# Kernel optimization log

Measured on AMD Instinct MI355X. Metric: run time of the kernel, lower is better.

The kernel has to match this reference:

```python
import math
import jax, jax.numpy as jnp
from jax import lax
import numpy as np

D_MODEL = 1024
BATCH = 16
SEQ = 4096
DEPTH = 4

MIX_WIDTH = D_MODEL
GMLP_GROUPS = 4
GMLP_GROUP_DIM = 128
GMLP_CHUNK = 128
GMLP_WIDTH = GMLP_GROUPS * GMLP_GROUP_DIM
GDN_HEADS = 4
GDN_HEAD_DIM = 128
GDN_WIDTH = GDN_HEADS * GDN_HEAD_DIM
GDN_CHUNK = 64
GDN_CONV = 4
DIFF_HEADS = 4
DIFF_QK_DIM = 64
DIFF_V_DIM = 2 * DIFF_QK_DIM
DIFF_WIDTH = DIFF_HEADS * DIFF_V_DIM
DSA_HEADS = 4
DSA_HEAD_DIM = 128
DSA_WIDTH = DSA_HEADS * DSA_HEAD_DIM
IDX_HEADS = 8
IDX_DIM = 64
IDX_TOPK_MAX = 256
Q_BLOCK = 128
REL_BUCKETS = 32
REL_MAX_DIST = 128
N_BIAS_HEADS = DIFF_HEADS + DSA_HEADS
D_FF = 2816
FFN_CONV = 3
EPS = 1e-6

EVEN_SIZES = (GMLP_WIDTH, GMLP_WIDTH, 3 * GDN_WIDTH, GDN_HEADS, GDN_HEADS, GDN_WIDTH)
ODD_SIZES = (DIFF_HEADS * 2 * DIFF_QK_DIM, DIFF_HEADS * 2 * DIFF_QK_DIM, DIFF_WIDTH,
             DSA_WIDTH, DSA_HEAD_DIM, DSA_HEAD_DIM, IDX_HEADS * IDX_DIM, IDX_DIM, IDX_HEADS)
EVEN_IN = sum(EVEN_SIZES)
ODD_IN = sum(ODD_SIZES)
N_EVEN = (DEPTH + 1) // 2
N_ODD = DEPTH // 2


def split_cols(t, sizes):
    return jnp.split(t, [int(s) for s in np.cumsum(sizes)[:-1]], axis=-1)


def rms_norm(x, g=None):
    xf = x.astype(jnp.float32)
    y = xf * lax.rsqrt(jnp.mean(xf * xf, axis=-1, keepdims=True) + EPS)
    if g is not None:
        y = y * g.astype(jnp.float32)
    return y.astype(x.dtype)


def layer_norm_plain(x):
    xf = x.astype(jnp.float32)
    xc = xf - jnp.mean(xf, axis=-1, keepdims=True)
    return (xc * lax.rsqrt(jnp.mean(xc * xc, axis=-1, keepdims=True) + EPS)).astype(x.dtype)


def l2_normalize(x):
    return x * lax.rsqrt(jnp.sum(x * x, axis=-1, keepdims=True) + EPS)


def causal_depthwise_conv(x, w):
    width, L = w.shape[0], x.shape[1]
    xp = jnp.pad(x, ((0, 0), (width - 1, 0), (0, 0)))
    out = xp[:, 0:L] * w[0]
    for j in range(1, width):
        out = out + xp[:, j:j + L] * w[j]
    return out


def rel_bucket(dist):
    exact = REL_BUCKETS // 2
    n = jnp.maximum(dist, 0)
    nf = jnp.maximum(n, exact).astype(jnp.float32)
    far = exact + (jnp.log(nf / exact) / math.log(REL_MAX_DIST / exact) * (REL_BUCKETS - exact)).astype(jnp.int32)
    return jnp.where(n < exact, n, jnp.minimum(far, REL_BUCKETS - 1))


def chunked_gmlp(u, v, w_s, b_s):
    B, L, _ = u.shape
    n = L // GMLP_CHUNK
    shp = (B, n, GMLP_CHUNK, GMLP_GROUPS, GMLP_GROUP_DIM)
    v = layer_norm_plain(v.reshape(shp))
    causal = jnp.tril(jnp.ones((GMLP_CHUNK, GMLP_CHUNK), dtype=bool))
    w = jnp.where(causal[None], w_s, 0.0)
    mixed = jnp.einsum('gts,bnsgc->bntgc', w, v) + b_s.T[None, None, :, :, None]
    return (u.reshape(shp) * mixed).reshape(B, L, GMLP_WIDTH)


def gated_delta_rule(q, k, v, beta, g):
    B, L, H, dk = q.shape
    dv = v.shape[-1]
    C = GDN_CHUNK
    n = L // C
    q = l2_normalize(q) * (dk ** -0.5)
    k = l2_normalize(k)

    def chunks(t):
        return jnp.moveaxis(t.reshape((B, n, C, H) + t.shape[3:]), 3, 1)

    q, k, v, beta, g = chunks(q), chunks(k), chunks(v), chunks(beta), chunks(g)
    g = jnp.cumsum(g, axis=-1)
    k_beta = k * beta[..., None]
    v_beta = v * beta[..., None]
    incl = jnp.tril(jnp.ones((C, C), dtype=bool))
    strict = jnp.tril(jnp.ones((C, C), dtype=bool), -1)
    decay = jnp.exp(jnp.where(incl, g[..., :, None] - g[..., None, :], -jnp.inf))
    lower = jnp.where(strict, jnp.einsum('bhnid,bhnjd->bhnij', k_beta, k) * decay, 0.0)
    eye = jnp.eye(C, dtype=q.dtype)
    t_inv = lax.linalg.triangular_solve(lower + eye, jnp.broadcast_to(eye, lower.shape),
                                        left_side=True, lower=True, unit_diagonal=True)
    u = t_inv @ v_beta
    w = t_inv @ (k_beta * jnp.exp(g)[..., None])
    intra = jnp.where(incl, jnp.einsum('bhnid,bhnjd->bhnij', q, k) * decay, 0.0)

    def step(state, inp):
        q_c, k_c, u_c, w_c, g_c, a_c = inp
        v_new = u_c - w_c @ state
        out = (q_c * jnp.exp(g_c)[..., None]) @ state + a_c @ v_new
        g_last = g_c[..., -1:]
        state = state * jnp.exp(g_last)[..., None] + jnp.einsum(
            'bhck,bhcv->bhkv', k_c * jnp.exp(g_last - g_c)[..., None], v_new)
        return state, out

    xs = tuple(jnp.moveaxis(t, 2, 0) for t in (q, k, u, w, g, intra))
    state0 = jnp.zeros((B, H, dk, dv), q.dtype)
    _, out = lax.scan(step, state0, xs)
    return jnp.transpose(out, (1, 0, 3, 2, 4)).reshape(B, L, H, dv)


def even_mixer(h, w_in, w_out, w_s, b_s, conv_w, a_log, dt_bias, out_norm_g):
    B, L, _ = h.shape
    u, v, qkv, b_raw, a_raw, z = split_cols(h @ w_in, EVEN_SIZES)
    y_a = chunked_gmlp(jax.nn.gelu(u), jax.nn.gelu(v), w_s, b_s)
    qkv = jax.nn.silu(causal_depthwise_conv(qkv, conv_w))
    q, k, vv = [t.reshape(B, L, GDN_HEADS, GDN_HEAD_DIM).astype(jnp.float32) for t in jnp.split(qkv, 3, axis=-1)]
    beta = jax.nn.sigmoid(b_raw.astype(jnp.float32))
    g = -jnp.exp(a_log.astype(jnp.float32)) * jax.nn.softplus(a_raw.astype(jnp.float32) + dt_bias.astype(jnp.float32))
    o = gated_delta_rule(q, k, vv, beta, g).astype(h.dtype)
    o = rms_norm(o, out_norm_g) * jax.nn.silu(z.reshape(B, L, GDN_HEADS, GDN_HEAD_DIM))
    y = jnp.concatenate([y_a, o.reshape(B, L, GDN_WIDTH)], axis=-1)
    return y @ w_out


def diff_attention(q, k, v, lam, bias_tab, sub_g, lambda_init):
    B, L, H, _, d = q.shape
    nb = L // Q_BLOCK
    k_pos = jnp.arange(L, dtype=jnp.int32)
    q_blocks = jnp.moveaxis(q.reshape(B, nb, Q_BLOCK, H, 2, d), 1, 0)

    def one_block(args):
        q_blk, blk = args
        q_pos = blk * Q_BLOCK + jnp.arange(Q_BLOCK, dtype=jnp.int32)
        dist = q_pos[:, None] - k_pos[None, :]
        bias = jnp.moveaxis(bias_tab[rel_bucket(dist)], -1, 0).astype(jnp.float32)
        logits = jnp.einsum('bqhmd,bkhmd->bhmqk', q_blk, k).astype(jnp.float32) * (d ** -0.5) + bias[None, :, None]
        logits = jnp.where(dist >= 0, logits, -jnp.inf)
        probs = jax.nn.softmax(logits, axis=-1)
        weights = probs[:, :, 0] - lam * probs[:, :, 1]
        return jnp.einsum('bhqk,bkhe->bqhe', weights.astype(v.dtype), v)

    out = lax.map(one_block, (q_blocks, jnp.arange(nb, dtype=jnp.int32)))
    out = jnp.moveaxis(out, 0, 1).reshape(B, L, H, v.shape[-1])
    return rms_norm(out, sub_g) * (1.0 - lambda_init)


def dsa_attention(q, k, v, q_idx, k_idx, w_idx, bias_tab):
    B, L, H, d = q.shape
    nb = L // Q_BLOCK
    top_k = min(IDX_TOPK_MAX, L // 4)
    k_pos = jnp.arange(L, dtype=jnp.int32)
    gather = jax.vmap(lambda t, i: t[i])

    def blocks(t):
        return jnp.moveaxis(t.reshape((B, nb, Q_BLOCK) + t.shape[2:]), 1, 0)

    def one_block(args):
        q_blk, qi_blk, wi_blk, blk = args
        q_pos = blk * Q_BLOCK + jnp.arange(Q_BLOCK, dtype=jnp.int32)
        s = jnp.einsum('bqhd,bkd->bqhk', qi_blk, k_idx).astype(jnp.float32) * (IDX_DIM ** -0.5)
        index = jnp.einsum('bqh,bqhk->bqk', wi_blk.astype(jnp.float32), jax.nn.relu(s))
        index = jnp.where(k_pos[None, :] <= q_pos[:, None], index, -jnp.inf)
        _, sel = lax.top_k(index, top_k)
        valid = sel <= q_pos[None, :, None]
        k_sel = gather(k, sel)
        v_sel = gather(v, sel)
        bias = jnp.moveaxis(bias_tab[rel_bucket(q_pos[None, :, None] - sel)], -1, 1).astype(jnp.float32)
        logits = jnp.einsum('bqhd,bqkd->bhqk', q_blk, k_sel).astype(jnp.float32) * (d ** -0.5) + bias
        logits = jnp.where(valid[:, None], logits, -jnp.inf)
        probs = jax.nn.softmax(logits, axis=-1)
        return jnp.einsum('bhqk,bqkd->bqhd', probs.astype(v.dtype), v_sel)

    out = lax.map(one_block, (blocks(q), blocks(q_idx), blocks(w_idx), jnp.arange(nb, dtype=jnp.int32)))
    return jnp.moveaxis(out, 0, 1).reshape(B, L, H * d)


def odd_mixer(h, w_in, w_out, diff_q_g, diff_k_g, diff_lam, diff_sub_g, dsa_q_g, dsa_k_g, rel_bias, lambda_init):
    B, L, _ = h.shape
    dq, dk, dv, sq, sk, sv, iq, ik, iw = split_cols(h @ w_in, ODD_SIZES)
    dq = rms_norm(dq.reshape(B, L, DIFF_HEADS, 2, DIFF_QK_DIM), diff_q_g)
    dk = rms_norm(dk.reshape(B, L, DIFF_HEADS, 2, DIFF_QK_DIM), diff_k_g)
    dv = dv.reshape(B, L, DIFF_HEADS, DIFF_V_DIM)
    lf = diff_lam.astype(jnp.float32)
    lam = jnp.exp(jnp.sum(lf[0] * lf[1])) - jnp.exp(jnp.sum(lf[2] * lf[3])) + lambda_init
    y_c = diff_attention(dq, dk, dv, lam, rel_bias[:, :DIFF_HEADS], diff_sub_g, lambda_init).reshape(B, L, DIFF_WIDTH)
    sq = rms_norm(sq.reshape(B, L, DSA_HEADS, DSA_HEAD_DIM), dsa_q_g)
    sk = rms_norm(sk, dsa_k_g)
    iq = iq.reshape(B, L, IDX_HEADS, IDX_DIM)
    iw = iw * (IDX_HEADS ** -0.5)
    y_d = dsa_attention(sq, sk, sv, iq, ik, iw, rel_bias[:, DIFF_HEADS:])
    y = jnp.concatenate([y_c, y_d], axis=-1)
    return y @ w_out


def conv_ffn(h, w_up, conv_w, conv_b, w_down):
    up = causal_depthwise_conv(h @ w_up, conv_w) + conv_b
    gate, val = jnp.split(up, 2, axis=-1)
    return (jax.nn.silu(gate) * val) @ w_down


def setup_inputs(seed: int = 0) -> dict:
    key = jax.random.key(seed)
    ks = iter(jax.random.split(key, 32))

    def nrm(shape, scale):
        return jax.random.normal(next(ks), shape, jnp.float32) * scale

    def gain(shape):
        return 1.0 + nrm(shape, 0.02)

    out_scale = (2 * DEPTH) ** -0.5
    dt = jnp.exp(jax.random.uniform(next(ks), (N_EVEN, GDN_HEADS), jnp.float32, math.log(1e-3), math.log(1e-1)))
    a_init = jax.random.uniform(next(ks), (N_EVEN, GDN_HEADS), jnp.float32, 1.0, 16.0)
    return {
        'x': nrm((BATCH, SEQ, D_MODEL), 1.0),
        'rel_bias': nrm((REL_BUCKETS, N_BIAS_HEADS), 0.5),
        'mix_norm_g': gain((DEPTH, D_MODEL)),
        'ev_w_in': nrm((N_EVEN, D_MODEL, EVEN_IN), D_MODEL ** -0.5),
        'ev_w_out': nrm((N_EVEN, MIX_WIDTH, D_MODEL), MIX_WIDTH ** -0.5 * out_scale),
        'gmlp_w_s': nrm((N_EVEN, GMLP_GROUPS, GMLP_CHUNK, GMLP_CHUNK), GMLP_CHUNK ** -0.5),
        'gmlp_b_s': 1.0 + nrm((N_EVEN, GMLP_GROUPS, GMLP_CHUNK), 0.1),
        'gdn_conv_w': nrm((N_EVEN, GDN_CONV, 3 * GDN_WIDTH), GDN_CONV ** -0.5),
        'gdn_a_log': jnp.log(a_init),
        'gdn_dt_bias': dt + jnp.log(-jnp.expm1(-dt)),
# ... rest of the reference not shown
```

## Files before the change

### kernel.hip

```cpp
#include <hip/hip_runtime.h>
#include <hip/hip_cooperative_groups.h>
#include <cstdio>
namespace cg = cooperative_groups;

#define LAS __attribute__((address_space(3)))
typedef _Float16 h16;
typedef _Float16 h16x2 __attribute__((ext_vector_type(2)));
typedef _Float16 h16x4 __attribute__((ext_vector_type(4)));
typedef _Float16 h16x8 __attribute__((ext_vector_type(8)));
typedef float f32x2 __attribute__((ext_vector_type(2)));
typedef float f32x4 __attribute__((ext_vector_type(4)));
typedef float f32x16 __attribute__((ext_vector_type(16)));
typedef unsigned u32x4 __attribute__((ext_vector_type(4)));
typedef unsigned u32x2 __attribute__((ext_vector_type(2)));

constexpr int T = 65536, D = 1024, SEQ = 4096, NBATCH = 16, DEPTH = 4;
constexpr int EV_N = 3328, EV_SRC = 3080, OD_N = 3072, OD_SRC = 2888, FF = 2816, FF2 = 5632;
constexpr float EPS = 1e-6f;
constexpr int NTHREADS = 512;
constexpr int LDS_BYTES = 147456;

constexpr size_t SZ_WIN_E = (size_t)EV_N * D * 2, SZ_WIN_O = (size_t)OD_N * D * 2, SZ_WOUT = (size_t)D * D * 2, SZ_WUP = (size_t)FF2 * D * 2, SZ_WDN = (size_t)D * FF * 2;
constexpr size_t WS_WIN_E = 0;
constexpr size_t WS_WIN_O = WS_WIN_E + 2 * SZ_WIN_E;
constexpr size_t WS_WOUT = WS_WIN_O + 2 * SZ_WIN_O;
constexpr size_t WS_WUP = WS_WOUT + 4 * SZ_WOUT;
constexpr size_t WS_WDN = WS_WUP + 4 * SZ_WUP;
constexpr size_t WS_HB = WS_WDN + 4 * SZ_WDN;
constexpr size_t WS_RSQ = WS_HB + (size_t)T * D * 2;
constexpr size_t WS_BA = WS_RSQ + (size_t)9 * T * 4;
constexpr size_t WS_GWS = WS_BA + (size_t)T * 8 * 4;
constexpr size_t WS_BIASD = WS_GWS + (size_t)2 * 4 * 128 * 128 * 2;
constexpr size_t WS_MISC = WS_BIASD + 8 * 132 * 4;
constexpr size_t WS_GCL = WS_MISC + 256;
constexpr size_t WS_GTAB = WS_GCL + (size_t)(T / 64) * 4 * 4;
constexpr size_t WS_HALO = WS_GTAB + 2 * 4 * 128 * 4;
constexpr size_t WS_R = WS_HALO + (size_t)(T / 64) * 2 * FF2 * 2;
constexpr size_t R_PROJ = 0;
constexpr size_t R_Y = (size_t)T * EV_N * 2;
constexpr size_t R_G = R_Y + (size_t)T * D * 2;
constexpr size_t R_QG = R_G, R_KDT = R_G + (size_t)T * 512 * 2, R_INTRA = R_KDT + (size_t)T * 512 * 2;
constexpr size_t R_END = (size_t)T * FF2 * 2;
constexpr size_t WS_END = WS_R + R_END;

struct Params {
    const float* in[24];
    float* out;
    unsigned char* ws;
    int ph_lo, ph_hi;
};

typedef const __attribute__((address_space(4))) Params CParams;
__device__ __forceinline__ CParams* launder_kp() { CParams* q = (CParams*)__builtin_amdgcn_kernarg_segment_ptr(); asm volatile("" : "+s"(q)); return q; }

__device__ __forceinline__ int opaque_bid() { int b = blockIdx.x; asm volatile("" : "+v"(b)); return __builtin_amdgcn_readfirstlane(b); }

__device__ __forceinline__ int hw_lane() { unsigned m = ~0u; asm volatile("" : "+s"(m)); return (int)__builtin_amdgcn_mbcnt_hi(m, __builtin_amdgcn_mbcnt_lo(m, 0u)); }
#define TIDX (wid_s * 64 + hw_lane())

__device__ __forceinline__ float wave_sum(float v) {
#pragma unroll
    for (int o = 32; o > 0; o >>= 1) v += __shfl_xor(v, o);
    return v;
}
__device__ __forceinline__ float gelu_tanh(float x) { const float z = 1.5957691216f * (x + 0.044715f * x * x * x); return x * __builtin_amdgcn_rcpf(1.f + __expf(-z)); }
__device__ __forceinline__ float silu_f(float x) { return x * __builtin_amdgcn_rcpf(1.f + __expf(-x)); }
__device__ __forceinline__ u32x4 pack8(const f32x4 a, const f32x4 b) {
    h16x8 h; h[0] = (h16)a[0]; h[1] = (h16)a[1]; h[2] = (h16)a[2]; h[3] = (h16)a[3]; h[4] = (h16)b[0]; h[5] = (h16)b[1]; h[6] = (h16)b[2]; h[7] = (h16)b[3];
    return __builtin_bit_cast(u32x4, h);
}

namespace pg8 {
constexpr int BM = 256, BK = 64, HALF = 128, HTB = HALF * BK * 2, STAGE_BYTES = 8 * HTB, NXCD = 8, WGM = 8;
__device__ __forceinline__ int lds_byte(int r, int c) { const int st = (r >> 4) * 2 + (c >> 5), rr = r & 15, cc = c & 31, ob = rr * 64 + cc * 2; return st * 1024 + (ob ^ (((ob >> 9) & 1) << 5)); }
__device__ __forceinline__ void stage_rc(int b, int& R, int& C) { const int st = b / 1024, sb = b % 1024, swz = sb ^ (((sb >> 9) & 1) << 5); R = (st >> 1) * 16 + swz / 64; C = (st & 1) * 32 + (swz % 64) / 2; }
__device__ __forceinline__ int perm32(int rho) { const int n = rho >> 4, i = rho & 15; return 8 * (i >> 2) + 4 * n + (i & 3); }
struct Unit { int pm, pn; };
struct Gemm { const h16* A; const h16* Bt; int M, N, K, lda; };
struct StaticOrder {
    int nM, nN, nwg, G, c;
    __device__ void init(int M, int N, int G_, int c_) { nM = M / BM; nN = N / BM; nwg = nM * nN; G = G_; c = c_; }
    __device__ bool next(int i, Unit& u) const {
        const long L = (long)i * G + c; if (L >= nwg) return false;
        int wgid = (int)L; { const int q = nwg / NXCD, r = nwg % NXCD, xcd = wgid % NXCD, off = wgid / NXCD; wgid = (xcd < r ? xcd * (q + 1) : r * (q + 1) + (xcd - r) * q) + off; }
        const int nig = WGM * nN, gid = wgid / nig, fm = gid * WGM, gsz = (nM - fm) < WGM ? (nM - fm) : WGM;
        u.pm = fm + ((wgid % nig) % gsz); u.pn = (wgid % nig) / gsz; return true;
    }
};

template <class Epi>
// ... 99 lines not shown
        const int row0 = u.pm * BM + wr * 64 + fr, col0 = u.pn * BM + wc * 32 + 8 * fq;
        const bool dg = u.pn < gelu_tiles, isba = (u.pn == ba_tile);
        float rsv[2][4];
#pragma unroll
        for (int ai = 0; ai < 2; ++ai)
#pragma unroll
            for (int m = 0; m < 4; ++m) rsv[ai][m] = rowsq[row0 + ai * HALF + m * 16];
#pragma unroll
        for (int ai = 0; ai < 2; ++ai)
#pragma unroll
            for (int m = 0; m < 4; ++m) {
                const int r = row0 + ai * HALF + m * 16;
                const float rs = rsqrtf(rsv[ai][m] * (1.0f / 1024.0f) + EPS);
#pragma unroll
                for (int bj = 0; bj < 2; ++bj) {
                    f32x4 v0 = acc[ai][bj][m][0] * rs, v1 = acc[ai][bj][m][1] * rs;
                    if (isba) {
                        if (bj == 0 && wc == 0 && fq == 0) { *(f32x4*)(ba + (size_t)r * 8) = v0; *(f32x4*)(ba + (size_t)r * 8 + 4) = v1; }
                    } else {
                        if (dg) {
#pragma unroll
                            for (int j = 0; j < 4; ++j) { v0[j] = gelu_tanh(v0[j]); v1[j] = gelu_tanh(v1[j]); }
                        }
                        const u32x4 w = pack8(v0, v1);
                        *(u32x4*)(O + (size_t)r * ldc + col0 + bj * HALF) = w;
                        if (halo != nullptr && m == 3 && fr >= 14) *(u32x4*)(halo + ((size_t)(r >> 6) * 2 + (fr - 14)) * ldc + col0 + bj * HALF) = w;
                    }
                }
            }
    }
};
struct EpiResid {
    static constexpr bool PERM = false;
    float* H; h16* HB; float* rsq_next;
    __device__ __forceinline__ void operator()(const f32x4 (&acc)[2][2][4][2], const Unit& u, int wr, int wc, int fr, int fq) const {
        const int row0 = u.pm * BM + wr * 64 + fr, col0 = u.pn * BM + wc * 32 + 4 * fq;
        f32x4 hin[2][2], hnx[2][2];
#pragma unroll
        for (int bj = 0; bj < 2; ++bj)
#pragma unroll
            for (int n = 0; n < 2; ++n) hin[bj][n] = *(const f32x4*)(H + (size_t)row0 * D + col0 + bj * HALF + n * 16);
#pragma unroll
        for (int g = 0; g < 8; ++g) {
            const int ai = g >> 2, m = g & 3;
            const int r = row0 + ai * HALF + m * 16; float ss = 0.f;
            if (g < 7) { const int rn = row0 + ((g + 1) >> 2) * HALF + ((g + 1) & 3) * 16;
#pragma unroll
                for (int bj = 0; bj < 2; ++bj)
#pragma unroll
                    for (int n = 0; n < 2; ++n) hnx[bj][n] = *(const f32x4*)(H + (size_t)rn * D + col0 + bj * HALF + n * 16); }
#pragma unroll
            for (int bj = 0; bj < 2; ++bj)
#pragma unroll
                for (int n = 0; n < 2; ++n) {
                    const size_t o = (size_t)r * D + col0 + bj * HALF + n * 16;
                    f32x4 hv = hin[bj][n]; hv += acc[ai][bj][m][n]; *(f32x4*)(H + o) = hv;
                    ss += hv[0] * hv[0] + hv[1] * hv[1] + hv[2] * hv[2] + hv[3] * hv[3];
                    h16x4 hh; hh[0] = (h16)hv[0]; hh[1] = (h16)hv[1]; hh[2] = (h16)hv[2]; hh[3] = (h16)hv[3];
                    *(h16x4*)(HB + o) = hh;
                }
            ss += __shfl_xor(ss, 16); ss += __shfl_xor(ss, 32);
            if (fq == 0) atomicAdd(rsq_next + r, ss);
#pragma unroll
            for (int bj = 0; bj < 2; ++bj)
#pragma unroll
                for (int n = 0; n < 2; ++n) hin[bj][n] = hnx[bj][n];
        }
    }
};

template <int CTRL> __device__ __forceinline__ float dppmov(const float oldv, const float src) {
    return __builtin_bit_cast(float, __builtin_amdgcn_update_dpp(__builtin_bit_cast(int, oldv), __builtin_bit_cast(int, src), CTRL, 0xf, 0xf, false)); }
struct EpiUpFused {
    static constexpr bool PERM = true;
    h16* act; const float* rowsq; const float* cw; const float* cb; h16* sb; LAS float* xch;
    __device__ __forceinline__ void operator()(const f32x4 (&acc_c)[2][2][4][2], const Unit& u, int wr, int wc, int fr, int fq) const {
        f32x4 (&acc)[2][2][4][2] = const_cast<f32x4 (&)[2][2][4][2]>(acc_c);
        const int row0 = u.pm * BM + wr * 64 + fr, jl = wc * 32 + 8 * fq, ch0 = u.pn * 128 + jl;
        float rsv[2][4];
#pragma unroll
        for (int ai = 0; ai < 2; ++ai)
#pragma unroll
            for (int m = 0; m < 4; ++m) rsv[ai][m] = rowsq[row0 + ai * HALF + m * 16];
#pragma unroll
        for (int ai = 0; ai < 2; ++ai)
#pragma unroll
            for (int m = 0; m < 4; ++m) { const float rs = rsqrtf(rsv[ai][m] * (1.0f / 1024.0f) + EPS);
#pragma unroll
                for (int bj = 0; bj < 2; ++bj)
#pragma unroll
                    for (int n = 0; n < 2; ++n) acc[ai][bj][m][n] *= rs; }
        if (fr >= 14) {
// ... 128 lines not shown
        }
        __syncthreads();
#pragma unroll
        for (int i = 0; i < 8; ++i) { const int n = i * 8 + (tid >> 6), k = tid & 63; Wt[(size_t)(nt * 64 + n) * K + kt * 64 + k] = (h16)tile[k * 65 + n]; }
        __syncthreads();
    }
}

__device__ __forceinline__ void phase_prep(const int wid_s, CParams& p, LAS unsigned char* lds) {
    int tid_ = TIDX; asm volatile("" : "+v"(tid_));
    const int tid = tid_, lane = tid & 63, wave = tid >> 6;
    unsigned char* ws = p.ws;
    LAS float* tile = (LAS float*)lds;
    const float* mix_g = p.in[2]; const float* ffn_g = p.in[19];
    for (int l = 0; l < DEPTH; ++l) {
        const int j = l >> 1;
        if ((l & 1) == 0) conv_weight(wid_s, tile, p.in[3] + (size_t)j * D * EV_SRC, D, EV_SRC, (h16*)(ws + WS_WIN_E + j * SZ_WIN_E), EV_N, mix_g + l * D, 1);
        else conv_weight(wid_s, tile, p.in[11] + (size_t)j * D * OD_SRC, D, OD_SRC, (h16*)(ws + WS_WIN_O + j * SZ_WIN_O), OD_N, mix_g + l * D, 2);
        const float* wo = (l & 1) == 0 ? p.in[4] + (size_t)j * D * D : p.in[12] + (size_t)j * D * D;
        conv_weight(wid_s, tile, wo, D, D, (h16*)(ws + WS_WOUT + l * SZ_WOUT), D, nullptr, 0);
        conv_weight(wid_s, tile, p.in[20] + (size_t)l * D * FF2, D, FF2, (h16*)(ws + WS_WUP + l * SZ_WUP), FF2, ffn_g + l * D, 3);
        conv_weight(wid_s, tile, p.in[23] + (size_t)l * FF * D, FF, D, (h16*)(ws + WS_WDN + l * SZ_WDN), D, nullptr, 0);
    }
    const float* x = p.in[0]; float* out = p.out; h16* hb = (h16*)(ws + WS_HB); float* rsq = (float*)(ws + WS_RSQ);
    const int bid8 = opaque_bid() * 8;
    for (int row = bid8 + wave; row < T; row += gridDim.x * 8) {
        float ss = 0.f;
        f32x4 xv4[4];
#pragma unroll
        for (int i = 0; i < 4; ++i) xv4[i] = *(const f32x4*)(x + (size_t)row * D + i * 256 + lane * 4);
#pragma unroll
        for (int i = 0; i < 4; ++i) {
            const size_t o = (size_t)row * D + i * 256 + lane * 4;
            const f32x4 v = xv4[i]; *(f32x4*)(out + o) = v;
            h16x4 hh; hh[0] = (h16)v[0]; hh[1] = (h16)v[1]; hh[2] = (h16)v[2]; hh[3] = (h16)v[3]; *(h16x4*)(hb + o) = hh;
            ss += v[0] * v[0] + v[1] * v[1] + v[2] * v[2] + v[3] * v[3];
        }
        ss = wave_sum(ss);
        if (lane == 0) rsq[row] = ss;
    }
    for (size_t i = (size_t)opaque_bid() * NTHREADS + tid; i < (size_t)8 * T; i += (size_t)gridDim.x * NTHREADS) rsq[T + i] = 0.f;
    { const float* ws_ = p.in[5]; h16* gws = (h16*)(ws + WS_GWS);
      for (int i = opaque_bid() * NTHREADS + tid; i < 2 * 4 * 128 * 128; i += gridDim.x * NTHREADS) { const int s = i & 127, t = (i >> 7) & 127; gws[i] = (h16)(s <= t ? ws_[i] : 0.f); } }
    if (blockIdx.x == 0) {
        const float* rb = p.in[1]; float* bd = (float*)(ws + WS_BIASD);
        for (int i = tid; i < 8 * 129; i += NTHREADS) {
            const int h = i / 129, d = i % 129; int bucket;
            if (d < 16) bucket = d; else { const float nf = (float)d; int far = 16 + (int)(logf(nf / 16.0f) / 2.0794415416798357f * 16.0f); bucket = far < 31 ? far : 31; }
            bd[h * 132 + d] = rb[bucket * 8 + h] * 1.4426950408889634f;
        }
        { float* gt = (float*)(ws + WS_GTAB);
          for (int i = tid; i < 2 * 4 * 128; i += NTHREADS) { const int jj = i >> 9, kd = (i >> 7) & 3, c = i & 127;
              float v;
              if (kd == 0) v = p.in[13][jj * 64 + (c & 63)] * (0.125f * 1.4426950408889634f);
              else if (kd == 1) v = p.in[14][jj * 64 + (c & 63)];
              else if (kd == 2) v = p.in[17][jj * 128 + c] * (0.08838834764831845f * 1.4426950408889634f);
              else v = p.in[18][jj * 128 + c];
              gt[i] = v; } }
        if (tid < 2) { const float* dl = p.in[15] + tid * 4 * 64; float s1 = 0.f, s2 = 0.f; for (int i = 0; i < 64; ++i) { s1 += dl[i] * dl[64 + i]; s2 += dl[128 + i] * dl[192 + i]; }
            const int layer = 2 * tid + 1; const float li = 0.8f - 0.6f * expf(-0.3f * (float)layer);
            float* misc = (float*)(ws + WS_MISC); misc[tid * 2] = expf(s1) - expf(s2) + li; misc[tid * 2 + 1] = li; }
    }
}

__device__ __forceinline__ void phase_ffn_conv(const int wid_s, h16* up, const h16* halo, const float* __restrict__ cw, const float* __restrict__ cb) {
    const int nth = gridDim.x * NTHREADS;
    int tid_ = TIDX; asm volatile("" : "+v"(tid_));
// ... 275 lines not shown
                        proj[(size_t)(tc0 + i) * EV_N + (sel ? 0 : 512) + h * 128 + d] = (h16)acc[r]; }
                }
            }
            __syncthreads();
        }
    }
}

__device__ __forceinline__ void phase_gdn_scan(const int wid_s, CParams& p, LAS unsigned char* lds) {
    int tid_ = TIDX; asm volatile("" : "+v"(tid_));
    const int tid = tid_, lane = tid & 63, wave = tid >> 6, lr = lane & 15, lq = lane >> 4;
    unsigned char* ws = p.ws; unsigned char* R = ws + WS_R;
    const h16* proj = (const h16*)(R + R_PROJ); h16* y = (h16*)(R + R_Y);
    const h16* qg = (const h16*)(R + R_QG); const h16* kdt = (const h16*)(R + R_KDT); const h16* intra = (const h16*)(R + R_INTRA);
    const float* gcl = (const float*)(ws + WS_GCL);
    LAS h16* St = (LAS h16*)lds;
    LAS h16* Vnt = (LAS h16*)(lds + 17408);
    for (int chain = blockIdx.x; chain < 256; chain += gridDim.x) {
        const int b = chain >> 4, h = (chain >> 2) & 3, sl = chain & 3;
        for (int i = tid; i < 32 * 136; i += NTHREADS) St[i] = (h16)0.f;
        f32x4 st[2] = {{0.f, 0.f, 0.f, 0.f}, {0.f, 0.f, 0.f, 0.f}};
        const int vt = wave & 1, wq = wave >> 1;
        __syncthreads();
        int cur = 0;
        h16x8 wf[4], qf[4], inf[2], kf[2][2]; h16x4 uu; float egl;
        h16x8 wfn[4], qfn[4], infn[2], kfn[2][2]; h16x4 uun; float egln;
#define SCAN_LOAD(WF, UU, QF, INF, KF, EGL, nn) do { const int tc_ = b * SEQ + (nn) * 64; const int ch_ = (tc_ >> 6) * 4 + h; \
            _Pragma("unroll") for (int ks = 0; ks < 4; ++ks) WF[ks] = *(const h16x8*)(proj + (size_t)(tc_ + 16 * wq + lr) * EV_N + h * 128 + 32 * ks + 8 * lq); \
            UU = *(const h16x4*)(proj + (size_t)(tc_ + 16 * wq + lr) * EV_N + 512 + h * 128 + 32 * sl + 16 * vt + 4 * lq); \
            _Pragma("unroll") for (int ks = 0; ks < 4; ++ks) QF[ks] = *(const h16x8*)(qg + (size_t)(tc_ + 16 * wq + lr) * 512 + h * 128 + 32 * ks + 8 * lq); \
            _Pragma("unroll") for (int ks = 0; ks < 2; ++ks) INF[ks] = *(const h16x8*)(intra + ((size_t)ch_ * 64 + 16 * wq + lr) * 64 + 32 * ks + 8 * lq); \
            _Pragma("unroll") for (int i = 0; i < 2; ++i) _Pragma("unroll") for (int ks = 0; ks < 2; ++ks) KF[i][ks] = *(const h16x8*)(kdt + ((size_t)ch_ * 128 + 16 * (2 * wq + i) + lr) * 64 + 32 * ks + 8 * lq); \
            EGL = gcl[ch_]; } while (0)
        h16x8 wf3[4], qf3[4], inf3[2], kf3[2][2]; h16x4 uu3; float egl3;
#define SCAN_STEP(WF, UU, QF, INF, KF, EGL, nn) do { const int tc0 = b * SEQ + (nn) * 64; \
            const LAS h16* Sc = St + cur * (32 * 136); LAS h16* Sn = St + (cur ^ 1) * (32 * 136); \
            { f32x4 acc = {0.f, 0.f, 0.f, 0.f}; \
              _Pragma("unroll") for (int ks = 0; ks < 4; ++ks) acc = mma16(*(const LAS h16x8*)(Sc + (16 * vt + lr) * 136 + 32 * ks + 8 * lq), WF[ks], acc); \
              _Pragma("unroll") for (int r = 0; r < 4; ++r) Vnt[(16 * vt + 4 * lq + r) * 72 + 16 * wq + lr] = (h16)((float)UU[r] - acc[r]); } \
            __syncthreads(); \
            { f32x4 acc = {0.f, 0.f, 0.f, 0.f}; \
              _Pragma("unroll") for (int ks = 0; ks < 4; ++ks) acc = mma16(QF[ks], *(const LAS h16x8*)(Sc + (16 * vt + lr) * 136 + 32 * ks + 8 * lq), acc); \
              _Pragma("unroll") for (int ks = 0; ks < 2; ++ks) acc = mma16(INF[ks], *(const LAS h16x8*)(Vnt + (16 * vt + lr) * 72 + 32 * ks + 8 * lq), acc); \
              _Pragma("unroll") for (int r = 0; r < 4; ++r) y[(size_t)(tc0 + 16 * wq + 4 * lq + r) * D + 512 + h * 128 + 32 * sl + 16 * vt + lr] = (h16)acc[r]; } \
            _Pragma("unroll") for (int i = 0; i < 2; ++i) { f32x4 acc = st[i] * __expf(EGL); \
              _Pragma("unroll") for (int ks = 0; ks < 2; ++ks) acc = mma16(*(const LAS h16x8*)(Vnt + (16 * vt + lr) * 72 + 32 * ks + 8 * lq), KF[i][ks], acc); \
              st[i] = acc; \
              _Pragma("unroll") for (int r = 0; r < 4; ++r) Sn[(16 * vt + 4 * lq + r) * 136 + 16 * (2 * wq + i) + lr] = (h16)acc[r]; } \
            __syncthreads(); cur ^= 1; } while (0)
        SCAN_LOAD(wf, uu, qf, inf, kf, egl, 0);
        SCAN_LOAD(wfn, uun, qfn, infn, kfn, egln, 1);
#pragma unroll 1
        for (int n = 0; n < 64; n += 3) {
            { const int nn = n + 2 < 64 ? n + 2 : 63; SCAN_LOAD(wf3, uu3, qf3, inf3, kf3, egl3, nn); }
            SCAN_STEP(wf, uu, qf, inf, kf, egl, n);
            if (n + 1 < 64) {
                { const int nn = n + 3 < 64 ? n + 3 : 63; SCAN_LOAD(wf, uu, qf, inf, kf, egl, nn); }
                SCAN_STEP(wfn, uun, qfn, infn, kfn, egln, n + 1);
            }
            if (n + 2 < 64) {
                { const int nn = n + 4 < 64 ? n + 4 : 63; SCAN_LOAD(wfn, uun, qfn, infn, kfn, egln, nn); }
                SCAN_STEP(wf3, uu3, qf3, inf3, kf3, egl3, n + 2);
            }
        }
#undef SCAN_STEP
#undef SCAN_LOAD
    }
}

__device__ __forceinline__ void phase_gdn_gate(const int wid_s, CParams& p, int j) {
    int tid_ = TIDX; asm volatile("" : "+v"(tid_));
    const int tid = tid_, lane = tid & 63, wave = tid >> 6;
    unsigned char* R = p.ws + WS_R; const h16* proj = (const h16*)(R + R_PROJ); h16* y = (h16*)(R + R_Y);
    const float* gn = p.in[10] + j * 128;
    float gg[8];
#pragma unroll
    for (int e = 0; e < 8; ++e) gg[e] = gn[(8 * lane + e) & 127];
    const int bid8 = opaque_bid() * 8;
    for (int t = bid8 + wave; t < T; t += gridDim.x * 8) {
        h16x8* yp = (h16x8*)(y + (size_t)t * D + 512 + 8 * lane);
        h16x8 ov = *yp; const h16x8 zv = *(const h16x8*)(proj + (size_t)t * EV_N + 2560 + 8 * lane);
        float x[8], ss = 0.f;
#pragma unroll
        for (int e = 0; e < 8; ++e) { x[e] = (float)ov[e]; ss += x[e] * x[e]; }
        ss += __shfl_xor(ss, 1); ss += __shfl_xor(ss, 2); ss += __shfl_xor(ss, 4); ss += __shfl_xor(ss, 8);
        const float rs = rsqrtf(ss * (1.f / 128.f) + EPS);
#pragma unroll
        for (int e = 0; e < 8; ++e) ov[e] = (h16)(x[e] * rs * gg[e] * silu_f((float)zv[e]));
        *yp = ov;
    }
}

__device__ __forceinline__ f32x16 mma32(const h16x8 a, const h16x8 b, const f32x16 c) { return __builtin_amdgcn_mfma_f32_32x32x16_f16(a, b, c, 0, 0, 0); }
constexpr size_t R_SC = R_G;

__device__ __forceinline__ void phase_odd_prep(const int wid_s, CParams& p, int j) {
    int tid_ = TIDX; asm volatile("" : "+v"(tid_));
    const int tid = tid_, lane = tid & 63, wave = tid >> 6;
// ... 150 lines not shown
    __syncthreads();
    if (mp == 0) {
        const float lam = misc[j * 2], li = misc[j * 2 + 1];
        const float* sg = p.in[16] + j * 128;
        float ss = 0.f;
#pragma unroll
        for (int d = 0; d < 4; ++d)
#pragma unroll
            for (int i = 0; i < 16; ++i) { const float v = o[d][i] * inv - lam * Ox[(qs * 64 + d * 16 + i) * 64 + lane]; o[d][i] = v; ss += v * v; }
        ss += __shfl_xor(ss, 32);
        const float rs = rsqrtf(ss * (1.f / 128.f) + EPS) * (1.f - li);
#pragma unroll
        for (int d = 0; d < 4; ++d)
#pragma unroll
            for (int i = 0; i < 16; ++i) { const int dv = 32 * d + (i & 3) + 8 * (i >> 2) + 4 * hh;
                y[(size_t)(tb0 + q0 + r) * D + h * 128 + dv] = (h16)(o[d][i] * rs * sg[dv]); }
    }
}

constexpr size_t R_BM = (size_t)T * OD_N * 2;
__device__ __forceinline__ void dsa_select_item(CParams& p, LAS unsigned char* lds, int b, int qblk, int tid_in, int wave) {
    int tid = tid_in; asm volatile("" : "+v"(tid)); const int lane = tid & 63;
    unsigned char* R = p.ws + WS_R; const h16* proj = (const h16*)(R + R_PROJ);
    unsigned long long* bm = (unsigned long long*)(R + R_BM);
    float* scw = (float*)(R + R_SC) + (size_t)blockIdx.x * 32 * 4096;
    const int tb0 = b * SEQ; const int q0 = qblk * 32 + 4 * wave;
    {
        LAS h16* Aq = (LAS h16*)(lds + 40960);
        LAS float* Wq = (LAS float*)(lds + 77824);
        __syncthreads();
        {   const int Rr = tid >> 1, half = tid & 1, a = Rr >> 5, r = Rr & 31;
            const int rho = (r & 3) + 4 * (r >> 3), hd = rho & 7, qloc = 2 * ((r >> 2) & 1) + (rho >> 3);
            const h16* src = proj + (size_t)(tb0 + qblk * 32 + 4 * a + qloc) * OD_N + 2304 + hd * 64 + half * 32;
            h16x8 tq4[4]; h16 wv1 = (h16)0.f;
#pragma unroll
            for (int c = 0; c < 4; ++c) tq4[c] = *(const h16x8*)(src + c * 8);
            if (tid < 256) wv1 = proj[(size_t)(tb0 + qblk * 32 + (tid >> 3)) * OD_N + 2880 + (tid & 7)];
#pragma unroll
            for (int c = 0; c < 4; ++c) *(LAS h16x8*)(Aq + Rr * 72 + half * 32 + c * 8) = tq4[c];
            if (tid < 256) Wq[tid] = (float)wv1;
        }
        __syncthreads();
        const int r = lane & 31, hk = lane >> 5;
        const int nk32 = qblk + 1;
        const h16* kp0 = proj + (size_t)(tb0 + r) * OD_N + 2816 + 8 * hk;
        h16x8 bf[4], bn[4];
        if (wave < nk32) {
#pragma unroll
            for (int s = 0; s < 4; ++s) bf[s] = *(const h16x8*)(kp0 + (size_t)wave * 32 * OD_N + 16 * s);
        }
        for (int kt = wave; kt < nk32; kt += 8) {
            const int ktn = kt + 8 < nk32 ? kt + 8 : kt;
#pragma unroll
            for (int s = 0; s < 4; ++s) bn[s] = *(const h16x8*)(kp0 + (size_t)ktn * 32 * OD_N + 16 * s);
            const int kp = kt * 32 + r;
#pragma unroll 1
            for (int a = 0; a < 8; ++a) {
                f32x16 acc;
#pragma unroll
                for (int i = 0; i < 16; ++i) acc[i] = 0.f;
#pragma unroll
                for (int s = 0; s < 4; ++s) acc = mma32(*(const LAS h16x8*)(Aq + (32 * a + r) * 72 + 16 * s + 8 * hk), bf[s], acc);
#pragma unroll
                for (int qq = 0; qq < 2; ++qq) { const int qi = 4 * a + 2 * hk + qq;
                    const f32x4 w0 = *(const LAS f32x4*)(Wq + qi * 8), w1 = *(const LAS f32x4*)(Wq + qi * 8 + 4);
                    float sv = 0.f;
#pragma unroll
                    for (int e = 0; e < 4; ++e) { sv += w0[e] * fmaxf(acc[8 * qq + e], 0.f); sv += w1[e] * fmaxf(acc[8 * qq + 4 + e], 0.f); }
                    const int qpq = qblk * 32 + qi;
                    scw[(size_t)qi * 4096 + kp] = kp <= qpq ? sv : -INFINITY; }
            }
#pragma unroll
            for (int s = 0; s < 4; ++s) bf[s] = bn[s];
// ... 194 lines not shown
        unsigned spins = 0;
        while (__hip_atomic_load(ctr, __ATOMIC_RELAXED, __HIP_MEMORY_SCOPE_AGENT) < target) { __builtin_amdgcn_s_sleep(1); if (++spins > (1u << 24)) break; }
        __builtin_amdgcn_fence(__ATOMIC_ACQUIRE, "agent");
        asm volatile("s_waitcnt vmcnt(0)" ::: "memory");
    }
    __syncthreads();
}

__global__ void __launch_bounds__(NTHREADS, 2) mk_fwd(Params p_unused) {
    extern __shared__ __attribute__((aligned(16))) unsigned char lds_raw[];
    LAS unsigned char* lds = (LAS unsigned char*)lds_raw;
    cg::grid_group grid = cg::this_grid();
    const int wid_s = __builtin_amdgcn_readfirstlane((int)(threadIdx.x >> 6));
    int ph = 0;
    const int ph_lo = launder_kp()->ph_lo, ph_hi = launder_kp()->ph_hi;
#define PHASE_BEGIN if (ph >= ph_lo && ph < ph_hi) { CParams& p = *launder_kp(); unsigned char* ws = p.ws; h16* hb = (h16*)(ws + WS_HB); float* rsq = (float*)(ws + WS_RSQ); unsigned char* R = ws + WS_R; (void)hb; (void)rsq; (void)R;
#define PHASE_END   if (ph + 1 < ph_hi) { if (ph == 0) grid.sync(); else grid_barrier((unsigned*)(launder_kp()->ws + WS_MISC + 128), (unsigned)ph, wid_s); } } ++ph;

    PHASE_BEGIN phase_prep(wid_s, p, lds); PHASE_END

    for (int l = 0; l < DEPTH; ++l) {
        const int j = l >> 1;
        if ((l & 1) == 0) {
            PHASE_BEGIN {
                pg8::Gemm g{hb, (const h16*)(ws + WS_WIN_E + j * SZ_WIN_E), T, EV_N, D, D}; pg8::StaticOrder S; S.init(T, EV_N, gridDim.x, blockIdx.x);
                pg8::EpiStoreH E{(h16*)(R + R_PROJ), EV_N, rsq + (size_t)(2 * l) * T, 4, 12, (float*)(ws + WS_BA), nullptr};
                pg8::gemm_phase<pg8::EpiStoreH>(lds, g, S, E, wid_s);
            } PHASE_END
            PHASE_BEGIN phase_even_mix(wid_s, p, j, lds); PHASE_END
            PHASE_BEGIN phase_gdn_scan(wid_s, p, lds); PHASE_END
            PHASE_BEGIN phase_gdn_gate(wid_s, p, j); PHASE_END
            PHASE_BEGIN {
                pg8::Gemm g{(const h16*)(R + R_Y), (const h16*)(ws + WS_WOUT + l * SZ_WOUT), T, D, D, D}; pg8::StaticOrder S; S.init(T, D, gridDim.x, blockIdx.x);
                pg8::EpiResid E{p.out, hb, rsq + (size_t)(2 * l + 1) * T};
                pg8::gemm_phase<pg8::EpiResid>(lds, g, S, E, wid_s);
            } PHASE_END
        } else {
            PHASE_BEGIN {
                pg8::Gemm g{hb, (const h16*)(ws + WS_WIN_O + j * SZ_WIN_O), T, OD_N, D, D}; pg8::StaticOrder S; S.init(T, OD_N, gridDim.x, blockIdx.x);
                pg8::EpiOddIn E{(h16*)(R + R_PROJ), OD_N, rsq + (size_t)(2 * l) * T, (const float*)(ws + WS_GTAB) + j * 512, (LAS float*)(lds + 131072)};
                pg8::gemm_phase<pg8::EpiOddIn>(lds, g, S, E, wid_s);
            } PHASE_END
            PHASE_BEGIN phase_odd_attn(wid_s, p, j, l, lds); PHASE_END
            PHASE_BEGIN {
                pg8::Gemm g{(const h16*)(R + R_Y), (const h16*)(ws + WS_WOUT + l * SZ_WOUT), T, D, D, D}; pg8::StaticOrder S; S.init(T, D, gridDim.x, blockIdx.x);
                pg8::EpiResid E{p.out, hb, rsq + (size_t)(2 * l + 1) * T};
                pg8::gemm_phase<pg8::EpiResid>(lds, g, S, E, wid_s);
            } PHASE_END
        }
        PHASE_BEGIN {
            pg8::Gemm g{hb, (const h16*)(ws + WS_WUP + l * SZ_WUP), T, FF2, D, D}; pg8::StaticOrder S; S.init(T, FF2, gridDim.x, blockIdx.x);
            pg8::EpiUpFused E{(h16*)R, rsq + (size_t)(2 * l + 1) * T, p.in[21] + (size_t)l * 3 * FF2, p.in[22] + (size_t)l * FF2, (h16*)(ws + WS_HALO), (LAS float*)(lds + 131072)};
            pg8::gemm_phase<pg8::EpiUpFused>(lds, g, S, E, wid_s);
        } PHASE_END
        PHASE_BEGIN phase_ffn_fixup(wid_s, (h16*)R, (const h16*)(ws + WS_HALO), p.in[21] + (size_t)l * 3 * FF2, p.in[22] + (size_t)l * FF2); PHASE_END
        PHASE_BEGIN {
            pg8::Gemm g{(const h16*)R, (const h16*)(ws + WS_WDN + l * SZ_WDN), T, D, FF, FF}; pg8::StaticOrder S; S.init(T, D, gridDim.x, blockIdx.x);
            pg8::EpiResid E{p.out, hb, rsq + (size_t)(2 * l + 2) * T};
            pg8::gemm_phase<pg8::EpiResid>(lds, g, S, E, wid_s);
        } PHASE_END
    }
}

extern "C" void kernel_launch(void* const* d_in, const int* in_sizes, int n_in, void* d_out, int out_size, void* d_ws, size_t ws_size, hipStream_t stream) {
    static int grid_blocks = 0;
    if (grid_blocks == 0) {
        if (ws_size < WS_END) { fprintf(stderr, "kernel_launch: workspace too small: %zu < %zu\n", ws_size, (size_t)WS_END); grid_blocks = -1; return; }
        int dev = 0, cus = 0, per_cu = 0;
        hipGetDevice(&dev);
        hipDeviceGetAttribute(&cus, hipDeviceAttributeMultiprocessorCount, dev);
        if (hipFuncSetAttribute((const void*)mk_fwd, hipFuncAttributeMaxDynamicSharedMemorySize, LDS_BYTES) != hipSuccess) { fprintf(stderr, "kernel_launch: hipFuncSetAttribute failed\n"); grid_blocks = -1; return; }
        hipOccupancyMaxActiveBlocksPerMultiprocessor(&per_cu, (const void*)mk_fwd, NTHREADS, LDS_BYTES);
        if (per_cu < 1) per_cu = 1;
        grid_blocks = cus * 1;
        fprintf(stderr, "kernel_launch: cus %d per_cu %d grid %d ws %zu need %zu\n", cus, per_cu, grid_blocks, ws_size, (size_t)WS_END);
    }
    if (grid_blocks < 0) return;
    if (hipMemsetAsync((char*)d_ws + WS_MISC + 128, 0, 64, stream) != hipSuccess) { fprintf(stderr, "kernel_launch: memset failed\n"); return; }
    Params p{};
    for (int i = 0; i < 24; ++i) p.in[i] = (const float*)d_in[i];
    p.out = (float*)d_out; p.ws = (unsigned char*)d_ws; p.ph_lo = 0; p.ph_hi = 1000;
    void* args[] = {&p};
    hipError_t e = hipLaunchCooperativeKernel((const void*)mk_fwd, dim3(grid_blocks), dim3(NTHREADS), args, LDS_BYTES, stream);
    if (e != hipSuccess) fprintf(stderr, "cooperative launch failed: %s (grid %d)\n", hipGetErrorString(e), grid_blocks);
}
```

Measured before the change: 14.21 ms.

## Keep residual stream in fp16, write fp32 output only at last layer

The residual epilogue now reads the previous hidden state from the fp16 copy and accumulates into it, instead of reading and writing a separate fp32 residual buffer. The final fp32 output is written only in the last FFN down-projection, and the initial copy of x into the fp32 output is dropped. This is meant to cut residual memory traffic by roughly half per GEMM epilogue, at the cost of accumulating the residual stream in fp16, which may lose precision across layers. The GDN scan loop is also simplified from a triple-buffered, manually unrolled prefetch to a single-step double-buffered loop, and the odd-layer query staging no longer goes through registers, with a small hw_lane simplification alongside.

```diff
diff --git a/kernel.hip b/kernel.hip
--- a/kernel.hip
+++ b/kernel.hip
@@ -55,7 +55,7 @@
 
 __device__ __forceinline__ int opaque_bid() { int b = blockIdx.x; asm volatile("" : "+v"(b)); return __builtin_amdgcn_readfirstlane(b); }
 
-__device__ __forceinline__ int hw_lane() { unsigned m = ~0u; asm volatile("" : "+s"(m)); return (int)__builtin_amdgcn_mbcnt_hi(m, __builtin_amdgcn_mbcnt_lo(m, 0u)); }
+__device__ __forceinline__ int hw_lane() { return (int)__builtin_amdgcn_mbcnt_hi(~0u, __builtin_amdgcn_mbcnt_lo(~0u, 0u)); }
 #define TIDX (wid_s * 64 + hw_lane())
 
 __device__ __forceinline__ float wave_sum(float v) {
@@ -221,14 +221,14 @@
 };
 struct EpiResid {
     static constexpr bool PERM = false;
-    float* H; h16* HB; float* rsq_next;
+    h16* HB; float* rsq_next; float* OUT;
     __device__ __forceinline__ void operator()(const f32x4 (&acc)[2][2][4][2], const Unit& u, int wr, int wc, int fr, int fq) const {
         const int row0 = u.pm * BM + wr * 64 + fr, col0 = u.pn * BM + wc * 32 + 4 * fq;
-        f32x4 hin[2][2], hnx[2][2];
+        h16x4 hin[2][2], hnx[2][2];
 #pragma unroll
         for (int bj = 0; bj < 2; ++bj)
 #pragma unroll
-            for (int n = 0; n < 2; ++n) hin[bj][n] = *(const f32x4*)(H + (size_t)row0 * D + col0 + bj * HALF + n * 16);
+            for (int n = 0; n < 2; ++n) hin[bj][n] = *(const h16x4*)(HB + (size_t)row0 * D + col0 + bj * HALF + n * 16);
 #pragma unroll
         for (int g = 0; g < 8; ++g) {
             const int ai = g >> 2, m = g & 3;
@@ -237,16 +237,17 @@
 #pragma unroll
                 for (int bj = 0; bj < 2; ++bj)
 #pragma unroll
-                    for (int n = 0; n < 2; ++n) hnx[bj][n] = *(const f32x4*)(H + (size_t)rn * D + col0 + bj * HALF + n * 16); }
+                    for (int n = 0; n < 2; ++n) hnx[bj][n] = *(const h16x4*)(HB + (size_t)rn * D + col0 + bj * HALF + n * 16); }
 #pragma unroll
             for (int bj = 0; bj < 2; ++bj)
 #pragma unroll
                 for (int n = 0; n < 2; ++n) {
                     const size_t o = (size_t)r * D + col0 + bj * HALF + n * 16;
-                    f32x4 hv = hin[bj][n]; hv += acc[ai][bj][m][n]; *(f32x4*)(H + o) = hv;
+                    f32x4 hv; hv[0] = (float)hin[bj][n][0]; hv[1] = (float)hin[bj][n][1]; hv[2] = (float)hin[bj][n][2]; hv[3] = (float)hin[bj][n][3];
+                    hv += acc[ai][bj][m][n];
                     ss += hv[0] * hv[0] + hv[1] * hv[1] + hv[2] * hv[2] + hv[3] * hv[3];
-                    h16x4 hh; hh[0] = (h16)hv[0]; hh[1] = (h16)hv[1]; hh[2] = (h16)hv[2]; hh[3] = (h16)hv[3];
-                    *(h16x4*)(HB + o) = hh;
+                    if (OUT != nullptr) *(f32x4*)(OUT + o) = hv;
+                    else { h16x4 hh; hh[0] = (h16)hv[0]; hh[1] = (h16)hv[1]; hh[2] = (h16)hv[2]; hh[3] = (h16)hv[3]; *(h16x4*)(HB + o) = hh; }
                 }
             ss += __shfl_xor(ss, 16); ss += __shfl_xor(ss, 32);
             if (fq == 0) atomicAdd(rsq_next + r, ss);
@@ -441,7 +442,7 @@
 #pragma unroll
         for (int i = 0; i < 4; ++i) {
             const size_t o = (size_t)row * D + i * 256 + lane * 4;
-            const f32x4 v = xv4[i]; *(f32x4*)(out + o) = v;
+            const f32x4 v = xv4[i];
             h16x4 hh; hh[0] = (h16)v[0]; hh[1] = (h16)v[1]; hh[2] = (h16)v[2]; hh[3] = (h16)v[3]; *(h16x4*)(hb + o) = hh;
             ss += v[0] * v[0] + v[1] * v[1] + v[2] * v[2] + v[3] * v[3];
         }
@@ -783,38 +784,45 @@
             _Pragma("unroll") for (int ks = 0; ks < 2; ++ks) INF[ks] = *(const h16x8*)(intra + ((size_t)ch_ * 64 + 16 * wq + lr) * 64 + 32 * ks + 8 * lq); \
             _Pragma("unroll") for (int i = 0; i < 2; ++i) _Pragma("unroll") for (int ks = 0; ks < 2; ++ks) KF[i][ks] = *(const h16x8*)(kdt + ((size_t)ch_ * 128 + 16 * (2 * wq + i) + lr) * 64 + 32 * ks + 8 * lq); \
             EGL = gcl[ch_]; } while (0)
-        h16x8 wf3[4], qf3[4], inf3[2], kf3[2][2]; h16x4 uu3; float egl3;
-#define SCAN_STEP(WF, UU, QF, INF, KF, EGL, nn) do { const int tc0 = b * SEQ + (nn) * 64; \
-            const LAS h16* Sc = St + cur * (32 * 136); LAS h16* Sn = St + (cur ^ 1) * (32 * 136); \
-            { f32x4 acc = {0.f, 0.f, 0.f, 0.f}; \
-              _Pragma("unroll") for (int ks = 0; ks < 4; ++ks) acc = mma16(*(const LAS h16x8*)(Sc + (16 * vt + lr) * 136 + 32 * ks + 8 * lq), WF[ks], acc); \
-              _Pragma("unroll") for (int r = 0; r < 4; ++r) Vnt[(16 * vt + 4 * lq + r) * 72 + 16 * wq + lr] = (h16)((float)UU[r] - acc[r]); } \
-            __syncthreads(); \
-            { f32x4 acc = {0.f, 0.f, 0.f, 0.f}; \
-              _Pragma("unroll") for (int ks = 0; ks < 4; ++ks) acc = mma16(QF[ks], *(const LAS h16x8*)(Sc + (16 * vt + lr) * 136 + 32 * ks + 8 * lq), acc); \
-              _Pragma("unroll") for (int ks = 0; ks < 2; ++ks) acc = mma16(INF[ks], *(const LAS h16x8*)(Vnt + (16 * vt + lr) * 72 + 32 * ks + 8 * lq), acc); \
-              _Pragma("unroll") for (int r = 0; r < 4; ++r) y[(size_t)(tc0 + 16 * wq + 4 * lq + r) * D + 512 + h * 128 + 32 * sl + 16 * vt + lr] = (h16)acc[r]; } \
-            _Pragma("unroll") for (int i = 0; i < 2; ++i) { f32x4 acc = st[i] * __expf(EGL); \
-              _Pragma("unroll") for (int ks = 0; ks < 2; ++ks) acc = mma16(*(const LAS h16x8*)(Vnt + (16 * vt + lr) * 72 + 32 * ks + 8 * lq), KF[i][ks], acc); \
-              st[i] = acc; \
-              _Pragma("unroll") for (int r = 0; r < 4; ++r) Sn[(16 * vt + 4 * lq + r) * 136 + 16 * (2 * wq + i) + lr] = (h16)acc[r]; } \
-            __syncthreads(); cur ^= 1; } while (0)
         SCAN_LOAD(wf, uu, qf, inf, kf, egl, 0);
-        SCAN_LOAD(wfn, uun, qfn, infn, kfn, egln, 1);
-#pragma unroll 1
-        for (int n = 0; n < 64; n += 3) {
-            { const int nn = n + 2 < 64 ? n + 2 : 63; SCAN_LOAD(wf3, uu3, qf3, inf3, kf3, egl3, nn); }
-            SCAN_STEP(wf, uu, qf, inf, kf, egl, n);
-            if (n + 1 < 64) {
-                { const int nn = n + 3 < 64 ? n + 3 : 63; SCAN_LOAD(wf, uu, qf, inf, kf, egl, nn); }
-                SCAN_STEP(wfn, uun, qfn, infn, kfn, egln, n + 1);
-            }
-            if (n + 2 < 64) {
-                { const int nn = n + 4 < 64 ? n + 4 : 63; SCAN_LOAD(wfn, uun, qfn, infn, kfn, egln, nn); }
-                SCAN_STEP(wf3, uu3, qf3, inf3, kf3, egl3, n + 2);
-            }
-        }
-#undef SCAN_STEP
+        for (int n = 0; n < 64; ++n) {
+            const int tc0 = b * SEQ + n * 64;
+            const LAS h16* Sc = St + cur * (32 * 136); LAS h16* Sn = St + (cur ^ 1) * (32 * 136);
+            { const int nn = n + 1 < 64 ? n + 1 : n; SCAN_LOAD(wfn, uun, qfn, infn, kfn, egln, nn); }
+            {
+                f32x4 acc = {0.f, 0.f, 0.f, 0.f};
+#pragma unroll
+                for (int ks = 0; ks < 4; ++ks) acc = mma16(*(const LAS h16x8*)(Sc + (16 * vt + lr) * 136 + 32 * ks + 8 * lq), wf[ks], acc);
+#pragma unroll
+                for (int r = 0; r < 4; ++r) Vnt[(16 * vt + 4 * lq + r) * 72 + 16 * wq + lr] = (h16)((float)uu[r] - acc[r]);
+            }
+            __syncthreads();
+            {
+                f32x4 acc = {0.f, 0.f, 0.f, 0.f};
+#pragma unroll
+                for (int ks = 0; ks < 4; ++ks) acc = mma16(qf[ks], *(const LAS h16x8*)(Sc + (16 * vt + lr) * 136 + 32 * ks + 8 * lq), acc);
+#pragma unroll
+                for (int ks = 0; ks < 2; ++ks) acc = mma16(inf[ks], *(const LAS h16x8*)(Vnt + (16 * vt + lr) * 72 + 32 * ks + 8 * lq), acc);
+#pragma unroll
+                for (int r = 0; r < 4; ++r) y[(size_t)(tc0 + 16 * wq + 4 * lq + r) * D + 512 + h * 128 + 32 * sl + 16 * vt + lr] = (h16)acc[r];
+            }
+#pragma unroll
+            for (int i = 0; i < 2; ++i) {
+                f32x4 acc = st[i] * __expf(egl);
+#pragma unroll
+                for (int ks = 0; ks < 2; ++ks) acc = mma16(*(const LAS h16x8*)(Vnt + (16 * vt + lr) * 72 + 32 * ks + 8 * lq), kf[i][ks], acc);
+                st[i] = acc;
+#pragma unroll
+                for (int r = 0; r < 4; ++r) Sn[(16 * vt + 4 * lq + r) * 136 + 16 * (2 * wq + i) + lr] = (h16)acc[r];
+            }
+            __syncthreads();
+            cur ^= 1;
+#pragma unroll
+            for (int ks = 0; ks < 4; ++ks) { wf[ks] = wfn[ks]; qf[ks] = qfn[ks]; }
+#pragma unroll
+            for (int ks = 0; ks < 2; ++ks) { inf[ks] = infn[ks]; kf[0][ks] = kfn[0][ks]; kf[1][ks] = kfn[1][ks]; }
+            uu = uun; egl = egln;
+        }
 #undef SCAN_LOAD
     }
 }
@@ -1031,13 +1039,9 @@
         {   const int Rr = tid >> 1, half = tid & 1, a = Rr >> 5, r = Rr & 31;
             const int rho = (r & 3) + 4 * (r >> 3), hd = rho & 7, qloc = 2 * ((r >> 2) & 1) + (rho >> 3);
             const h16* src = proj + (size_t)(tb0 + qblk * 32 + 4 * a + qloc) * OD_N + 2304 + hd * 64 + half * 32;
-            h16x8 tq4[4]; h16 wv1 = (h16)0.f;
-#pragma unroll
-            for (int c = 0; c < 4; ++c) tq4[c] = *(const h16x8*)(src + c * 8);
-            if (tid < 256) wv1 = proj[(size_t)(tb0 + qblk * 32 + (tid >> 3)) * OD_N + 2880 + (tid & 7)];
-#pragma unroll
-            for (int c = 0; c < 4; ++c) *(LAS h16x8*)(Aq + Rr * 72 + half * 32 + c * 8) = tq4[c];
-            if (tid < 256) Wq[tid] = (float)wv1;
+#pragma unroll
+            for (int c = 0; c < 4; ++c) *(LAS h16x8*)(Aq + Rr * 72 + half * 32 + c * 8) = *(const h16x8*)(src + c * 8);
+            if (tid < 256) Wq[tid] = (float)proj[(size_t)(tb0 + qblk * 32 + (tid >> 3)) * OD_N + 2880 + (tid & 7)];
         }
         __syncthreads();
         const int r = lane & 31, hk = lane >> 5;
@@ -1298,7 +1302,7 @@
             PHASE_BEGIN phase_gdn_gate(wid_s, p, j); PHASE_END
             PHASE_BEGIN {
                 pg8::Gemm g{(const h16*)(R + R_Y), (const h16*)(ws + WS_WOUT + l * SZ_WOUT), T, D, D, D}; pg8::StaticOrder S; S.init(T, D, gridDim.x, blockIdx.x);
-                pg8::EpiResid E{p.out, hb, rsq + (size_t)(2 * l + 1) * T};
+                pg8::EpiResid E{hb, rsq + (size_t)(2 * l + 1) * T, nullptr};
                 pg8::gemm_phase<pg8::EpiResid>(lds, g, S, E, wid_s);
             } PHASE_END
         } else {
@@ -1310,7 +1314,7 @@
             PHASE_BEGIN phase_odd_attn(wid_s, p, j, l, lds); PHASE_END
             PHASE_BEGIN {
                 pg8::Gemm g{(const h16*)(R + R_Y), (const h16*)(ws + WS_WOUT + l * SZ_WOUT), T, D, D, D}; pg8::StaticOrder S; S.init(T, D, gridDim.x, blockIdx.x);
-                pg8::EpiResid E{p.out, hb, rsq + (size_t)(2 * l + 1) * T};
+                pg8::EpiResid E{hb, rsq + (size_t)(2 * l + 1) * T, nullptr};
                 pg8::gemm_phase<pg8::EpiResid>(lds, g, S, E, wid_s);
             } PHASE_END
         }
@@ -1322,7 +1326,7 @@
         PHASE_BEGIN phase_ffn_fixup(wid_s, (h16*)R, (const h16*)(ws + WS_HALO), p.in[21] + (size_t)l * 3 * FF2, p.in[22] + (size_t)l * FF2); PHASE_END
         PHASE_BEGIN {
             pg8::Gemm g{(const h16*)R, (const h16*)(ws + WS_WDN + l * SZ_WDN), T, D, FF, FF}; pg8::StaticOrder S; S.init(T, D, gridDim.x, blockIdx.x);
-            pg8::EpiResid E{p.out, hb, rsq + (size_t)(2 * l + 2) * T};
+            pg8::EpiResid E{hb, rsq + (size_t)(2 * l + 2) * T, (l == DEPTH - 1) ? p.out : nullptr};
             pg8::gemm_phase<pg8::EpiResid>(lds, g, S, E, wid_s);
         } PHASE_END
     }
```

After: 13.55 ms. -4.7%, faster.
